# Kernel optimization log

Hardware: AMD Instinct MI355X
Metric: run time of the kernel (lower is better)

Reference implementation:

```python
import jax
import jax.numpy as jnp
from jax import lax

D_MODEL = 1024
BATCH = 8
SEQ = 2048
DEPTH = 2

GRID_W = 64
CTX_LEN = 256
EPS = 1e-6
ROPE_BASE = 10000.0

GLA_HEADS = 4
GLA_DK = 128
GLA_DV = 256
GLA_GATE_RANK = 16
GLA_GATE_NORM = 16.0
GLA_CHUNK = 64
SWA_HEADS = 16
SWA_KV_HEADS = 2
SWA_GROUP = SWA_HEADS // SWA_KV_HEADS
SWA_HEAD_DIM = 64
WINDOW = 128
SWA_BLOCK = 128
MLA_HEADS = 8
MLA_Q_RANK = 384
MLA_KV_RANK = 256
MLA_NOPE = 128
MLA_ROPE = 64
MLA_V = 128
MLA_BLOCK = 128
D_FF = -(-(8 * D_MODEL) // (3 * 256)) * 256

IN_SPLITS = (
    GLA_HEADS * GLA_DK, GLA_HEADS * GLA_DK, GLA_HEADS * GLA_DV, GLA_HEADS * GLA_DV,
    GLA_GATE_RANK, GLA_GATE_RANK,
    SWA_HEADS * SWA_HEAD_DIM, SWA_KV_HEADS * SWA_HEAD_DIM, SWA_KV_HEADS * SWA_HEAD_DIM,
    MLA_Q_RANK, MLA_KV_RANK, MLA_ROPE,
    3 * D_MODEL,
)
D_IN = sum(IN_SPLITS)


def rmsnorm(x, g):
    x32 = x.astype(jnp.float32)
    y = x32 * lax.rsqrt(jnp.mean(x32 * x32, axis=-1, keepdims=True) + EPS)
    return (y * g.astype(jnp.float32)).astype(x.dtype)


def modulate(x, shift, scale):
    return x * (1 + scale) + shift


def split_cols(z):
    out, idx = [], 0
    for n in IN_SPLITS:
        out.append(z[..., idx:idx + n])
        idx += n
    return out


def to_heads(z, n):
    b_, t_, _ = z.shape
    return z.reshape(b_, t_, n, -1).transpose(0, 2, 1, 3)


def from_heads(z):
    b_, n, t_, d = z.shape
    return z.transpose(0, 2, 1, 3).reshape(b_, t_, n * d)


def grid_positions(n_tokens):
    rows = n_tokens // GRID_W
    row = jnp.broadcast_to(jnp.arange(rows, dtype=jnp.int32)[:, None], (rows, GRID_W)).reshape(-1)
    col = jnp.broadcast_to(jnp.arange(GRID_W, dtype=jnp.int32)[None, :], (rows, GRID_W)).reshape(-1)
    return row, col


def rope_1d(x, pos):
    half = x.shape[-1] // 2
    inv = jnp.power(ROPE_BASE, -jnp.arange(half, dtype=jnp.float32) / half)
    ang = pos.astype(jnp.float32)[:, None] * inv[None, :]
    cos, sin = jnp.cos(ang), jnp.sin(ang)
    x1 = x[..., :half].astype(jnp.float32)
    x2 = x[..., half:].astype(jnp.float32)
    return jnp.concatenate([x1 * cos - x2 * sin, x2 * cos + x1 * sin], axis=-1).astype(x.dtype)


def rope_2d(x, row, col):
    h = x.shape[-1] // 2
    return jnp.concatenate([rope_1d(x[..., :h], row), rope_1d(x[..., h:], col)], axis=-1)


def gla_chunked(q, k, v, log_a, s0, strict):
    b_, h_, t_, _ = q.shape
    dv = v.shape[-1]
    n = t_ // GLA_CHUNK
    ch = lambda z: z.astype(jnp.float32).reshape(b_, h_, n, GLA_CHUNK, z.shape[-1])
    q, k, v, log_a = ch(q), ch(k), ch(v), ch(log_a)
    cum = jnp.cumsum(log_a, axis=3)
    last = cum[:, :, :, -1:, :]
    q_dec = q * jnp.exp(cum)
    k_inv = k * jnp.exp(-cum)
    k_end = k * jnp.exp(last - cum)
    mask = jnp.tril(jnp.ones((GLA_CHUNK, GLA_CHUNK), dtype=bool), k=-1 if strict else 0)
    scores = jnp.where(mask, jnp.einsum('bhncd,bhnsd->bhncs', q_dec, k_inv), 0.0)
    o_intra = jnp.einsum('bhncs,bhnsv->bhncv', scores, v)
    kv_add = jnp.einsum('bhnsd,bhnsv->bhndv', k_end, v)
    decay = jnp.exp(last[:, :, :, 0, :])

    def step(state, xs):
        q_c, kv_c, dec_c = xs
        o_c = jnp.einsum('bhcd,bhdv->bhcv', q_c, state)
        return dec_c[..., None] * state + kv_c, o_c

    xs = (jnp.moveaxis(q_dec, 2, 0), jnp.moveaxis(kv_add, 2, 0), jnp.moveaxis(decay, 2, 0))
    s_fin, o_inter = lax.scan(step, s0.astype(jnp.float32), xs)
    o = o_intra + jnp.moveaxis(o_inter, 0, 2)
    return o.reshape(b_, h_, t_, dv), s_fin


def gla_bidir(q, k, v, la_f, la_b, s0_f, s0_b):
    flip = lambda z: jnp.flip(z, axis=2)
    o_f, s_f = gla_chunked(q, k, v, la_f, s0_f, strict=False)
    o_b, s_b = gla_chunked(flip(q), flip(k), flip(v), flip(la_b), s0_b, strict=True)
    return o_f + flip(o_b), s_f, s_b


def sink_attend(q, k, v, mask, sink):
    scale = q.shape[-1] ** -0.5
    s = jnp.einsum('bgrqd,bgkd->bgrqk', q, k, preferred_element_type=jnp.float32) * scale
    s = jnp.where(mask, s, -jnp.inf)
    sk = sink.astype(jnp.float32)[None, :, :, None, None]
    m = jnp.maximum(jnp.max(s, axis=-1, keepdims=True), sk)
    p = jnp.exp(s - m)
    den = jnp.sum(p, axis=-1, keepdims=True) + jnp.exp(sk - m)
    o = jnp.einsum('bgrqk,bgkd->bgrqd', p, v.astype(jnp.float32)) / den
    return o.astype(q.dtype)


def swa_latent(q, k, v, kc, vc, sink):
    b_, g_, r_, t_, d = q.shape
    nb = t_ // SWA_BLOCK
    span = 3 * SWA_BLOCK
    pad = ((0, 0), (0, 0), (SWA_BLOCK, SWA_BLOCK), (0, 0))
    kp, vp = jnp.pad(k, pad), jnp.pad(v, pad)
    off = jnp.arange(span) - SWA_BLOCK
    rel = off[None, :] - jnp.arange(SWA_BLOCK)[:, None]
    ctx_ok = jnp.ones((SWA_BLOCK, kc.shape[2]), dtype=bool)
    q_blocks = jnp.moveaxis(q.reshape(b_, g_, r_, nb, SWA_BLOCK, d), 3, 0)

    def one_block(args):
        i, q_i = args
        start = i * SWA_BLOCK
        k_i = jnp.concatenate([lax.dynamic_slice_in_dim(kp, start, span, axis=2), kc], axis=2)
        v_i = jnp.concatenate([lax.dynamic_slice_in_dim(vp, start, span, axis=2), vc], axis=2)
        key_pos = start + off
        band = (jnp.abs(rel) <= WINDOW) & ((key_pos >= 0) & (key_pos < t_))[None, :]
        return sink_attend(q_i, k_i, v_i, jnp.concatenate([band, ctx_ok], axis=1), sink)

    o = lax.map(one_block, (jnp.arange(nb), q_blocks))
    return jnp.moveaxis(o, 0, 3).reshape(b_, g_, r_, t_, d)


def mla_attend(qn, qr, kn, kr, v):
    b_, h_, t_, _ = qn.shape
    nb = t_ // MLA_BLOCK
    scale = (MLA_NOPE + MLA_ROPE) ** -0.5
    blocks = lambda z: jnp.moveaxis(z.reshape(b_, h_, nb, MLA_BLOCK, z.shape[-1]), 2, 0)

    def one_block(args):
        qn_i, qr_i = args
        s = jnp.einsum('bhqd,bhkd->bhqk', qn_i, kn, preferred_element_type=jnp.float32)
        s = s + jnp.einsum('bhqd,bkd->bhqk', qr_i, kr, preferred_element_type=jnp.float32)
        p = jax.nn.softmax(s * scale, axis=-1)
        return jnp.einsum('bhqk,bhkd->bhqd', p.astype(v.dtype), v)

    o = lax.map(one_block, (blocks(qn), blocks(qr)))
    return jnp.moveaxis(o, 0, 2).reshape(b_, h_, t_, v.shape[-1])


def token_mixer(h, hc, row, col, with_ctx_out, w_in, w_gk_fwd, b_gk_fwd, w_gk_bwd, b_gk_bwd,
                gla_norm, sinks, q_norm, w_q_up, kv_norm, w_kv_up, w_pa, w_pb, w_pc, w_o):
    (qa, ka, va, ga, gkf, gkb, qs, ks, vs, cq, ckv, kr, mg) = split_cols(h @ w_in)
    (qa_c, ka_c, va_c, ga_c, gkf_c, gkb_c, qs_c, ks_c, vs_c, cq_c, ckv_c, kr_c, mg_c) = split_cols(hc @ w_in)

    def gla_prep(q, k, v, gf, gb):
        la_f = jax.nn.log_sigmoid(gf @ w_gk_fwd + b_gk_fwd) / GLA_GATE_NORM
        la_b = jax.nn.log_sigmoid(gb @ w_gk_bwd + b_gk_bwd) / GLA_GATE_NORM
        return (to_heads(q, GLA_HEADS) * GLA_DK ** -0.5, to_heads(k, GLA_HEADS), to_heads(v, GLA_HEADS),
                to_heads(la_f, GLA_HEADS), to_heads(la_b, GLA_HEADS))

    def gla_post(o, g):
        return from_heads(rmsnorm(o, gla_norm)).astype(g.dtype) * jax.nn.silu(g)

    zero = jnp.zeros((hc.shape[0], GLA_HEADS, GLA_DK, GLA_DV), jnp.float32)
    o_a_c, s_f, s_b = gla_bidir(*gla_prep(qa_c, ka_c, va_c, gkf_c, gkb_c), zero, zero)
    o_a, _, _ = gla_bidir(*gla_prep(qa, ka, va, gkf, gkb), s_f, s_b)

    def swa_prep(q, k, v, rotate):
        q, k, v = to_heads(q, SWA_HEADS), to_heads(k, SWA_KV_HEADS), to_heads(v, SWA_KV_HEADS)
        if rotate:
            q, k = rope_2d(q, row, col), rope_2d(k, row, col)
        b_, _, t_, d = q.shape
        return q.reshape(b_, SWA_KV_HEADS, SWA_GROUP, t_, d), k, v

    def swa_post(o):
        b_, g_, r_, t_, d = o.shape
        return from_heads(o.reshape(b_, g_ * r_, t_, d))

    sink = sinks.reshape(SWA_KV_HEADS, SWA_GROUP)
    q_b, k_b, v_b = swa_prep(qs, ks, vs, True)
    q_bc, k_bc, v_bc = swa_prep(qs_c, ks_c, vs_c, False)
    o_b = swa_latent(q_b, k_b, v_b, k_bc, v_bc, sink)

    def mla_prep(cq_, ckv_, kr_, rotate):
        qf = to_heads(rmsnorm(cq_, q_norm) @ w_q_up, MLA_HEADS)
        kvf = to_heads(rmsnorm(ckv_, kv_norm) @ w_kv_up, MLA_HEADS)
        qn_, qr_ = qf[..., :MLA_NOPE], qf[..., MLA_NOPE:]
        kn_, v_ = kvf[..., :MLA_NOPE], kvf[..., MLA_NOPE:]
        if rotate:
            qr_, kr_ = rope_2d(qr_, row, col), rope_2d(kr_, row, col)
        return qn_, qr_, kn_, kr_, v_

    qn, qr, kn, kro, vm = mla_prep(cq, ckv, kr, True)
    qn_c, qr_c, kn_c, kro_c, vm_c = mla_prep(cq_c, ckv_c, kr_c, False)
    o_c = mla_attend(qn, qr, jnp.concatenate([kn, kn_c], axis=2), jnp.concatenate([kro, kro_c], axis=1),
                     jnp.concatenate([vm, vm_c], axis=2))

    def merge(y_a, y_b, y_c, gates):
        g_a, g_b, g_c = jnp.split(jax.nn.sigmoid(gates), 3, axis=-1)
        return (g_a * (y_a @ w_pa) + g_b * (y_b @ w_pb) + g_c * (y_c @ w_pc)) @ w_o

    y = merge(gla_post(o_a, ga), swa_post(o_b), from_heads(o_c), mg)
    if not with_ctx_out:
        return y, None
    l_c = hc.shape[1]
    o_b_c = sink_attend(q_bc, k_bc, v_bc, jnp.ones((l_c, l_c), dtype=bool), sink)
    o_c_c = mla_attend(qn_c, qr_c, kn_c, kro_c, vm_c)
    y_ctx = merge(gla_post(o_a_c, ga_c), swa_post(o_b_c), from_heads(o_c_c), mg_c)
    return y, y_ctx


def swiglu(h, w_in, w_out):
    gate, up = jnp.split(h @ w_in, 2, axis=-1)
    return (jax.nn.silu(gate) * up) @ w_out


def setup_inputs(seed: int = 0) -> dict:
    key = jax.random.key(seed)
    keys = iter(jax.random.split(key, 32))
    f32 = jnp.float32

    def w(shape, fan_in, gain=1.0):
        return jax.random.normal(next(keys), shape, f32) * (gain * fan_in ** -0.5)

    def norm_gain(shape):
        return 1.0 + 0.02 * jax.random.normal(next(keys), shape, f32)

    def small(shape, s):
        return s * jax.random.normal(next(keys), shape, f32)

    L = DEPTH
    return {
        'x': jax.random.normal(next(keys), (BATCH, SEQ, D_MODEL), f32),
# ... rest of the reference not shown
```

## Files before the change

kernel.hip:

```cpp
#include <hip/hip_runtime.h>
#include <hip/hip_cooperative_groups.h>
#include <cstdio>
#include <cstdint>
namespace cg = cooperative_groups;
#define DI __device__ __forceinline__
typedef unsigned short bf16_t;
typedef short bf16x8 __attribute__((ext_vector_type(8)));
typedef short s16x4 __attribute__((ext_vector_type(4)));
typedef float f32x4 __attribute__((ext_vector_type(4)));
typedef unsigned u32x2 __attribute__((ext_vector_type(2)));
typedef unsigned u32x4 __attribute__((ext_vector_type(4)));

constexpr int TT = 2304;
constexpr int BG = 4;
constexpr int NGRP = 2;
constexpr int R = BG * TT;
constexpr int RALL = 8 * TT;
constexpr float LOG2E = 1.4426950408889634f;

constexpr size_t OFF_CTR = 0;
constexpr size_t OFF_MOD = 4096;
constexpr size_t OFF_ROPE = OFF_MOD + 2 * 9 * 6144 * 4;
constexpr size_t OFF_RSQ = OFF_ROPE + 64 * 16 * 8;
constexpr size_t OFF_XBAR = OFF_RSQ + (size_t)2 * R * 4;
// ... 152 lines not shown
      for (int nt = 0; nt < 2; ++nt) fb[nt] = *(const bf16x8*)(base_ + brow + nt * 16 * 128);
#pragma unroll
      for (int mt = 0; mt < 4; ++mt)
#pragma unroll
        for (int nt = 0; nt < 2; ++nt) acc[mt][nt] = MFMA16(fb[nt], fa[mt], acc[mt][nt]);
    }
    if (more2) asm volatile("s_waitcnt vmcnt(5)" ::: "memory"); else asm volatile("s_waitcnt vmcnt(0)" ::: "memory");
    LDS_BARRIER();
    st = st == 2 ? 0 : st + 1;
  }
#undef GN_DMA
}
DI void zero_acc(f32x4 (&acc)[4][4]) {
#pragma unroll
  for (int a = 0; a < 4; ++a)
#pragma unroll
    for (int b = 0; b < 4; ++b) acc[a][b] = (f32x4){0.f, 0.f, 0.f, 0.f};
}

template <bool SWAP>
DI void gemm_tile2(const bf16_t* __restrict__ A, int lda, const bf16_t* __restrict__ Bt, int ldb, int K, unsigned char* lds,
                   f32x4 (&acc0)[4][4], f32x4 (&acc1)[4][4]) {
  const int tid = opaque_tid(), lane = tid & 63, w = tid >> 6, wm = w >> 1, wn = w & 1, l15 = lane & 15, quad = lane >> 4;
  const int lrow = tid >> 3;
  const int lchs = (tid & 7) ^ ((lrow >> 1) & 7);
  const int nk = K >> 6;
  const unsigned voffA = (unsigned)(lrow * lda + lchs * 8) * 2u, voffB = (unsigned)(lrow * ldb + lchs * 8) * 2u;
  const char* Ab = (const char*)A; const char* Bb = (const char*)Bt;
  LAS unsigned char* l3 = (LAS unsigned char*)dyn_lds;
  const int sw0 = ((quad ^ (l15 >> 1)) * 16), sw1 = (((4 + quad) ^ (l15 >> 1)) * 16);
  const int arow = (wm * 64 + l15) * 128, brow = 32768 + (wn * 64 + l15) * 128;
  constexpr int SB = 65536;
#define G2_DMA(KT, ST) do { \
    _Pragma("unroll") for (int i = 0; i < 4; ++i) __builtin_amdgcn_global_load_lds((const unsigned*)(Ab + (size_t)(64 * i * lda + (KT) * 64) * 2 + voffA), \
        (LAS unsigned*)(l3 + (ST) * SB + i * 8192 + w * 1024), 16, 0, 0); \
    _Pragma("unroll") for (int i = 0; i < 4; ++i) __builtin_amdgcn_global_load_lds((const unsigned*)(Bb + (size_t)(64 * i * ldb + (KT) * 64) * 2 + voffB), \
        (LAS unsigned*)(l3 + (ST) * SB + 32768 + i * 8192 + w * 1024), 16, 0, 0); } while (0)
  G2_DMA(0, 0);
  asm volatile("s_waitcnt vmcnt(0)" ::: "memory");
  LDS_BARRIER();
  for (int kt = 0; kt < nk; ++kt) {
    const int st = kt & 1;
    if (kt + 1 < nk) G2_DMA(kt + 1, st ^ 1);
#pragma unroll
    for (int ks = 0; ks < 2; ++ks) {
      const unsigned char* base_ = lds + st * SB + (ks ? sw1 : sw0);
      bf16x8 fa[4], fb0[4], fb1[4];
#pragma unroll
      for (int mt = 0; mt < 4; ++mt) fa[mt] = *(const bf16x8*)(base_ + arow + mt * 16 * 128);
#pragma unroll
      for (int nt = 0; nt < 4; ++nt) fb0[nt] = *(const bf16x8*)(base_ + brow + nt * 16 * 128);
#pragma unroll
      for (int nt = 0; nt < 4; ++nt) fb1[nt] = *(const bf16x8*)(base_ + brow + 128 * 128 + nt * 16 * 128);
#pragma unroll
      for (int mt = 0; mt < 4; ++mt)
#pragma unroll
        for (int nt = 0; nt < 4; ++nt) acc0[mt][nt] = SWAP ? MFMA16(fb0[nt], fa[mt], acc0[mt][nt]) : MFMA16(fa[mt], fb0[nt], acc0[mt][nt]);
#pragma unroll
      for (int mt = 0; mt < 4; ++mt)
#pragma unroll
        for (int nt = 0; nt < 4; ++nt) acc1[mt][nt] = SWAP ? MFMA16(fb1[nt], fa[mt], acc1[mt][nt]) : MFMA16(fa[mt], fb1[nt], acc1[mt][nt]);
    }
    asm volatile("s_waitcnt vmcnt(0)" ::: "memory");
    LDS_BARRIER();
  }
#undef G2_DMA
}


DI bool unit_of(long L, int nM, int nN, int& pm, int& pn);
DI bool unit_order(int i, int nM, int nN, int& pm, int& pn) { return unit_of((long)i * gridDim.x + blockIdx.x, nM, nN, pm, pn); }
DI bool unit_of(long L, int nM, int nN, int& pm, int& pn) {
  const int nwg = nM * nN;
  if (L >= nwg) return false;
  int wgid = (int)L;
  { const int q = nwg / 8, r = nwg % 8, xcd = wgid % 8, off = wgid / 8; wgid = (xcd < r ? xcd * (q + 1) : r * (q + 1) + (xcd - r) * q) + off; }
  const int nig = 8 * nN, gid = wgid / nig, fm = gid * 8, gsz = (nM - fm) < 8 ? (nM - fm) : 8;
  pm = fm + ((wgid % nig) % gsz); pn = (wgid % nig) / gsz;
  return true;
}

DI int colmap(int mode, int n) {
  if (mode == 1) { if (n < 3072) return n; if (n < 3104) return n + 1984; if (n < 5088) return n - 32; return n + 32; }
  if (mode == 2) { if (n < 2816) return (n >> 4) * 32 + (n & 15); const int j = n - 2816; return (j >> 4) * 32 + 16 + (j & 15); }
  return n;
}
DI void convert_wave_tile(const float* __restrict__ src, int K, int N, bf16_t* __restrict__ dst, int mode, const float* __restrict__ kscale,
                          int tile, float* wl, int lane) {
  const int ntn = N >> 4;
  const int tk = tile / ntn, tn = tile - tk * ntn;
  const int k0 = tk * 64, n0 = tn * 16;
  const float* sp = src + (size_t)(k0 + lane) * N + n0;
  const float4 v0 = *(const float4*)(sp), v1 = *(const float4*)(sp + 4), v2 = *(const float4*)(sp + 8), v3 = *(const float4*)(sp + 12);
  const float sc = kscale ? kscale[k0 + lane] : 1.0f;
  float* wr = wl + lane * 17;
  wr[0] = v0.x * sc; wr[1] = v0.y * sc; wr[2] = v0.z * sc; wr[3] = v0.w * sc; wr[4] = v1.x * sc; wr[5] = v1.y * sc; wr[6] = v1.z * sc; wr[7] = v1.w * sc;
  wr[8] = v2.x * sc; wr[9] = v2.y * sc; wr[10] = v2.z * sc; wr[11] = v2.w * sc; wr[12] = v3.x * sc; wr[13] = v3.y * sc; wr[14] = v3.z * sc; wr[15] = v3.w * sc;
  __builtin_amdgcn_fence(__ATOMIC_RELEASE, "wavefront");
  __builtin_amdgcn_wave_barrier();
  __builtin_amdgcn_fence(__ATOMIC_ACQUIRE, "wavefront");
  const int n = lane >> 2, kq = (lane & 3) * 16;
  const int np = colmap(mode, n0 + n);
  u32x4 o0, o1;
#pragma unroll
  for (int j = 0; j < 4; ++j) { o0[j] = pk2(wl[(kq + 2 * j) * 17 + n], wl[(kq + 2 * j + 1) * 17 + n]); o1[j] = pk2(wl[(kq + 8 + 2 * j) * 17 + n], wl[(kq + 9 + 2 * j) * 17 + n]); }
  bf16_t* dp = dst + (size_t)np * K + k0 + kq;
  *(u32x4*)(dp) = o0; *(u32x4*)(dp + 8) = o1;
  __builtin_amdgcn_fence(__ATOMIC_RELEASE, "wavefront");
  __builtin_amdgcn_wave_barrier();
  __builtin_amdgcn_fence(__ATOMIC_ACQUIRE, "wavefront");
}

DI void norm_phase(const Params& p, int l, int which, int b0, int nb, const float* xsrc, const float* csrc, bf16_t* H, bool skipctx) {
  const int tid = opaque_tid(), lane = tid & 63, w = tid >> 6;
  const float* MOD = (const float*)(p.ws + OFF_MOD);
  const float* gain = (which ? p.norm_ffn : p.norm_mix) + l * 1024;
  const int rows = nb * TT;
  for (int r = blockIdx.x * 8 + w; r < rows; r += gridDim.x * 8) {
    const int bl = r / TT, t = r - bl * TT, b = b0 + bl;
    if (t >= 2048 && skipctx) continue;
    const float* src = (t < 2048) ? xsrc + ((size_t)b * 2048 + t) * 1024 : csrc + ((size_t)b * 256 + (t - 2048)) * 1024;
    const float* mrow = MOD + (size_t)(l * 9 + (t < 2048 ? b : 8)) * 6144 + which * 3072;
    float4 v[4]; float ss = 0.f;
#pragma unroll
    for (int i = 0; i < 4; ++i) { v[i] = *(const float4*)(src + lane * 4 + 256 * i); ss += v[i].x * v[i].x + v[i].y * v[i].y + v[i].z * v[i].z + v[i].w * v[i].w; }
#pragma unroll
    for (int o = 32; o >= 1; o >>= 1) ss += shx(ss, lane, o);
    const float rstd = rsqrtf(ss * (1.0f / 1024.0f) + 1e-6f);
#pragma unroll
    for (int i = 0; i < 4; ++i) {
      const int col = lane * 4 + 256 * i;
      const float4 g = *(const float4*)(gain + col), sh = *(const float4*)(mrow + col), sc = *(const float4*)(mrow + 1024 + col);
      f32x4 o;
      o[0] = v[i].x * rstd * g.x * (1.f + sc.x) + sh.x; o[1] = v[i].y * rstd * g.y * (1.f + sc.y) + sh.y;
      o[2] = v[i].z * rstd * g.z * (1.f + sc.z) + sh.z; o[3] = v[i].w * rstd * g.w * (1.f + sc.w) + sh.w;
      *(u32x2*)(H + (size_t)r * 1024 + col) = pk4(o);
    }
  }
}

DI void rope_acc(f32x4 (&acc)[4][4], const float2* __restrict__ rope, int t0  , int l15, int quad) {
#pragma unroll
  for (int mt = 0; mt < 4; ++mt) {
    const int t = t0 + mt * 16 + l15;
    const int prow = t >> 6, pcol = t & 63;
    const float4* rpr = (const float4*)(rope + prow * 16 + quad * 4);
    const float4* rpc = (const float4*)(rope + pcol * 16 + quad * 4);
    const float4 r01 = rpr[0], r23 = rpr[1], c01 = rpc[0], c23 = rpc[1];
#pragma unroll
    for (int i = 0; i < 4; ++i) {
      const float2 cr = i == 0 ? make_float2(r01.x, r01.y) : i == 1 ? make_float2(r01.z, r01.w) : i == 2 ? make_float2(r23.x, r23.y) : make_float2(r23.z, r23.w);
      const float2 cc = i == 0 ? make_float2(c01.x, c01.y) : i == 1 ? make_float2(c01.z, c01.w) : i == 2 ? make_float2(c23.x, c23.y) : make_float2(c23.z, c23.w);
      const float a1 = acc[mt][0][i], a2 = acc[mt][1][i];
      acc[mt][0][i] = a1 * cr.x - a2 * cr.y; acc[mt][1][i] = a2 * cr.x + a1 * cr.y;
      const float b1 = acc[mt][2][i], b2 = acc[mt][3][i];
      acc[mt][2][i] = b1 * cc.x - b2 * cc.y; acc[mt][3][i] = b2 * cc.x + b1 * cc.y;
    }
    asm volatile("" ::: "memory");
  }
}
DI void store_rows_direct(const f32x4 (&acc)[4][4], bf16_t* dst, int ld, int wm, int l15, int quad, float scale) {
#pragma unroll
  for (int mt = 0; mt < 4; ++mt) {
    bf16_t* rp = dst + (size_t)(wm * 64 + mt * 16 + l15) * ld + quad * 4;
#pragma unroll
    for (int nt = 0; nt < 4; ++nt) *(u32x2*)(rp + nt * 16) = pk4(acc[mt][nt] * scale);
// ... 63 lines not shown
      float* rsq = (float*)(p.ws + OFF_RSQ) + (tn < 37 ? 0 : R) + r0;
#pragma unroll
      for (int mt = 0; mt < 4; ++mt) {
        float ss = 0.f;
#pragma unroll
        for (int nt = 0; nt < 4; ++nt) { const f32x4 v = acc[mt][nt]; ss += v[0] * v[0] + v[1] * v[1] + v[2] * v[2] + v[3] * v[3]; }
        ss += shx(ss, lane, 16); ss += shx(ss, lane, 32);
        if (quad == 0) atomicAdd(rsq + wm * 64 + mt * 16 + l15, ss);
      }
      if (tn < 37) stage_rows<4>(acc, lds, (bf16_t*)(act + A_CQ) + (size_t)r0 * 384 + (tn - 34) * 128, 384, 1.0f);
      else stage_rows<4>(acc, lds, (bf16_t*)(act + A_CKV) + (size_t)r0 * 256 + (tn - 37) * 128, 256, 1.0f);
    } else if (tn == 39) {
      if (wn == 0) {
        if (latent) rope_acc(acc, rope, wt0, l15, quad);
        store_rows_direct(acc, (bf16_t*)(act + A_KR) + (size_t)r0 * 64, 64, wm, l15, quad, 1.0f);
      } else {
        float* gkr = (float*)(act + A_GKR);
#pragma unroll
        for (int mt = 0; mt < 4; ++mt)
#pragma unroll
          for (int nt = 0; nt < 2; ++nt)
            *(f32x4*)(gkr + (size_t)(r0 + wm * 64 + mt * 16 + l15) * 32 + nt * 16 + quad * 4) = acc[mt][nt];
      }
    } else {
#pragma unroll
      for (int mt = 0; mt < 4; ++mt)
#pragma unroll
        for (int nt = 0; nt < 4; ++nt) {
          f32x4 v = acc[mt][nt];
          v[0] = fmaxf(sigmoidf_(v[0]), 1e-6f); v[1] = fmaxf(sigmoidf_(v[1]), 1e-6f); v[2] = fmaxf(sigmoidf_(v[2]), 1e-6f); v[3] = fmaxf(sigmoidf_(v[3]), 1e-6f);
          acc[mt][nt] = v;
        }
      stage_rows<4>(acc, lds, (bf16_t*)(act + A_MG) + (size_t)r0 * 3072 + (tn - 40) * 128, 3072, 1.0f);
    }
  }
}
DI void inproj_phase(const Params& p, int g, unsigned char* lds) {
  unsigned char* act = p.ws + OFF_ACT;
  const bf16_t* H = (const bf16_t*)(act + A_H);
  const bf16_t* W = (const bf16_t*)(p.ws + OFF_WM + WM_WIN);
  const int nunits = (R / 256) * 33;
  (void)nunits;
  for (int i_ = 0;; ++i_) {
    int tm, u;
    if (!unit_order(i_, R / 256, 33, tm, u)) break;
    const int r0 = tm * 256;
    if (u < 31) {
      const int tn0 = 2 * (u < 16 ? u : u + 1);
      f32x4 acc0[4][4], acc1[4][4]; zero_acc(acc0); zero_acc(acc1);
      if (tn0 >= 8 && tn0 < 16) gemm_tile2<false>(H + (size_t)r0 * 1024, 1024, W + (size_t)tn0 * 128 * 1024, 1024, 1024, lds, acc0, acc1);
      else gemm_tile2<true>(H + (size_t)r0 * 1024, 1024, W + (size_t)tn0 * 128 * 1024, 1024, 1024, lds, acc0, acc1);
      inproj_epi(p, acc0, tm, tn0, lds);
      inproj_epi(p, acc1, tm, tn0 + 1, lds);
    } else {
      const int tn = u + 1;
      f32x4 acc[4][4]; zero_acc(acc);
      if (tn == 33) gemm_tile<false, false>(H + (size_t)r0 * 1024, 1024, W + (size_t)tn * 128 * 1024, 1024, 1024, lds, acc);
      else gemm_tile<true, false>(H + (size_t)r0 * 1024, 1024, W + (size_t)tn * 128 * 1024, 1024, 1024, lds, acc);
      inproj_epi(p, acc, tm, tn, lds);
    }
  }
}

template <int K>
DI void row_rstd(const bf16_t* __restrict__ A, float* rs, int tid) {
  const int row = tid >> 1, half = tid & 1;
  const bf16_t* ap = A + (size_t)row * K + half * (K / 2);
  float ss = 0.f;
#pragma unroll 4
  for (int c = 0; c < K / 16; ++c) {
    const u32x4 v = *(const u32x4*)(ap + c * 8);
#pragma unroll
    for (int j = 0; j < 4; ++j) { const float a = bflo(v[j]), b = bfhi(v[j]); ss += a * a + b * b; }
  }
  ss += shx(ss, tid & 63, 1);
  if (half == 0) rs[row] = rsqrtf(ss / (float)K + 1e-6f);
}
DI void mlaup_phase(const Params& p, bool last, unsigned char* lds) {
  unsigned char* act = p.ws + OFF_ACT;
  const float2* rope = (const float2*)(p.ws + OFF_ROPE);
  const float* rsq_q = (const float*)(p.ws + OFF_RSQ);
  const float* rsq_kv = rsq_q + R;
  const int nrt_q = last ? BG * 8 : BG * 9;
  const int nq = nrt_q * 12, nkv = (R / 256) * 16;
  const int G_ = gridDim.x, b_ = blockIdx.x;
  for (int id = b_; id < nq; id += G_) {
    const int tid = opaque_tid(), lane = tid & 63, w = tid >> 6, wm = w >> 1, wn = w & 1, l15 = lane & 15, quad = lane >> 4;
    const int rt = id / 12, tn = id - rt * 12;
    const int tm = last ? (rt / 8) * 9 + (rt & 7) : rt;
    const int bl = tm / 9, tt = tm - bl * 9;
    const bool latent = tt < 8;
    const int r0 = tm * 256, t0 = tt * 256;
    const bf16_t* A = (const bf16_t*)(act + A_CQ) + (size_t)r0 * 384;
    f32x4 acc[4][4]; zero_acc(acc);
    gemm_tile<true, false>(A, 384, (const bf16_t*)(p.ws + OFF_WM + WM_WQU) + (size_t)tn * 128 * 384, 384, 384, lds, acc);
    const float sc = 0.07216878364870322f * LOG2E;
#pragma unroll
    for (int mt = 0; mt < 4; ++mt) { const float rv = rsqrtf(rsq_q[r0 + wm * 64 + mt * 16 + l15] * (1.0f / 384.0f) + 1e-6f) * sc;
#pragma unroll
      for (int nt = 0; nt < 4; ++nt) acc[mt][nt] *= rv; }
    const int g64 = tn * 2 + wn;
    if ((g64 % 3) == 2 && latent) rope_acc(acc, rope, t0 + wm * 64, l15, quad);
    stage_rows<4>(acc, lds, (bf16_t*)(act + A_QF) + (size_t)r0 * 1536 + tn * 128, 1536, 1.0f);
    __syncthreads();
  }
  for (int gid = b_ + ((nq - b_ + G_ - 1) / G_) * G_; gid < nq + nkv; gid += G_) {
    const int id = gid - nq;
    const int tid = opaque_tid(), lane = tid & 63, w = tid >> 6, wm = w >> 1, wn = w & 1, l15 = lane & 15, quad = lane >> 4;
    const int tm = id >> 4, tn = id & 15;
    const int bl = tm / 9, tt = tm - bl * 9;
    const int r0 = tm * 256, t0 = tt * 256;
    const bf16_t* A = (const bf16_t*)(act + A_CKV) + (size_t)r0 * 256;
    f32x4 acc[4][4]; zero_acc(acc);
    const bf16_t* W = (const bf16_t*)(p.ws + OFF_WM + WM_WKVU) + (size_t)tn * 128 * 256;
    if (tn & 1) {
      gemm_tile<false, false>(A, 256, W, 256, 256, lds, acc);
#pragma unroll
      for (int mt = 0; mt < 4; ++mt) {
        f32x4 rv = *(const f32x4*)(rsq_kv + r0 + wm * 64 + mt * 16 + quad * 4);
        rv[0] = rsqrtf(rv[0] * (1.0f / 256.0f) + 1e-6f); rv[1] = rsqrtf(rv[1] * (1.0f / 256.0f) + 1e-6f); rv[2] = rsqrtf(rv[2] * (1.0f / 256.0f) + 1e-6f); rv[3] = rsqrtf(rv[3] * (1.0f / 256.0f) + 1e-6f);
#pragma unroll
        for (int nt = 0; nt < 4; ++nt) acc[mt][nt] *= rv;
      }
      stage_cols(acc, lds, (bf16_t*)(act + A_VT) + ((size_t)bl * 1024 + (tn >> 1) * 128) * TT + t0);
    } else {
      gemm_tile<true, false>(A, 256, W, 256, 256, lds, acc);
#pragma unroll
      for (int mt = 0; mt < 4; ++mt) { const float rv = rsqrtf(rsq_kv[r0 + wm * 64 + mt * 16 + l15] * (1.0f / 256.0f) + 1e-6f);
#pragma unroll
        for (int nt = 0; nt < 4; ++nt) acc[mt][nt] *= rv; }
      stage_rows<4>(acc, lds, (bf16_t*)(act + A_KN) + (size_t)r0 * 1024 + (tn >> 1) * 128, 1024, 1.0f);
    }
    __syncthreads();
  }
}

template <int DKS, int NVT, int MT, bool MLA, bool HP = false>
DI void attn_item(const bf16_t* Qp, int ldq, bf16_t* Op, int ldo, const bf16_t* __restrict__ K1, int ldk1,
                  const bf16_t* __restrict__ K2, const bf16_t* __restrict__ Vt, int qrow0  , int qt0  ,
                  int krow0  , int ta0, int ta1, int tb0, int tb1, bool maskwin, bool has_sink, const float* sinkp,
                  unsigned char* lds) {
  constexpr int DK = DKS * 32, DV = NVT * 16, KSTR = DK * 2, KCH = DK / 8, KBYTES = 64 * KSTR, VBYTES = DV * 144, BUFB = KBYTES + VBYTES;
  const int tid = opaque_tid(), lane = tid & 63, w = tid >> 6, l15 = lane & 15, quad = lane >> 4;
  bf16x8 qf[MT][DKS];
#pragma unroll
  for (int mt = 0; mt < MT; ++mt)
#pragma unroll
    for (int ks = 0; ks < DKS; ++ks)
      qf[mt][ks] = *(const bf16x8*)(Qp + (size_t)(qrow0 + (HP ? w * 16 : w * 16 * MT + mt * 16) + l15) * ldq + (HP ? mt * 64 : 0) + ks * 32 + quad * 8);
  f32x4 o[MT][NVT];
  float mrow[MT], lrow[MT];
#pragma unroll
  for (int mt = 0; mt < MT; ++mt) {
    mrow[mt] = has_sink ? sinkp[HP ? mt : 0] * LOG2E : -INFINITY;
    lrow[mt] = (has_sink && quad == 0) ? 1.0f : 0.0f;
#pragma unroll
    for (int nv = 0; nv < NVT; ++nv) o[mt][nv] = (f32x4){0.f, 0.f, 0.f, 0.f};
  }
  const int na = ta1 - ta0, ntl = na + (tb1 - tb0);
  constexpr int NKL = (64 * KCH) / 512;
  constexpr int NVL = (DV * 8) / 512;
  u32x4 rk[NKL], rv[NVL];
#define AT_LOAD(J) do { const int kt_ = (J) < na ? ta0 + (J) : tb0 + ((J) - na); const size_t kr0_ = (size_t)krow0 + (size_t)kt_ * 64; \
    _Pragma("unroll") for (int i = 0; i < NKL; ++i) { const int idx = tid + 512 * i, key = idx / KCH, cc = idx - key * KCH; \
      if (MLA) rk[i] = (cc < 16) ? *(const u32x4*)(K1 + (kr0_ + key) * ldk1 + cc * 8) : *(const u32x4*)(K2 + (kr0_ + key) * 64 + (cc - 16) * 8); \
      else rk[i] = *(const u32x4*)(K1 + (kr0_ + key) * ldk1 + cc * 8); } \
    _Pragma("unroll") for (int i = 0; i < NVL; ++i) { const int idx = tid + 512 * i, dv = idx >> 3, cc = idx & 7; \
      rv[i] = *(const u32x4*)(Vt + (size_t)dv * TT + kt_ * 64 + cc * 8); } } while (0)
#define AT_STORE(BUF) do { unsigned char* ks_ = lds + (BUF) * BUFB; unsigned char* vs_ = ks_ + KBYTES; \
    _Pragma("unroll") for (int i = 0; i < NKL; ++i) { const int idx = tid + 512 * i, key = idx / KCH, cc = idx - key * KCH; \
      *(u32x4*)(ks_ + key * KSTR + (((cc & ~7) | ((cc & 7) ^ ((key >> 1) & 7))) * 16)) = rk[i]; } \
    _Pragma("unroll") for (int i = 0; i < NVL; ++i) { const int idx = tid + 512 * i, dv = idx >> 3, cc = idx & 7; *(u32x4*)(vs_ + dv * 144 + cc * 16) = rv[i]; } } while (0)
  AT_LOAD(0);
  AT_STORE(0);
  if (ntl > 1) AT_LOAD(1);
  LDS_BARRIER();
  const int ksw = (l15 >> 1) & 7;
  for (int j = 0; j < ntl; ++j) {
    const unsigned char* Ks = lds + (j & 1) * BUFB;
    const unsigned char* Vs = Ks + KBYTES;
    const int kt = j < na ? ta0 + j : tb0 + (j - na);
    const bool masked = maskwin && (j < na);
    f32x4 s[MT][4];
#pragma unroll
    for (int mt = 0; mt < MT; ++mt)
#pragma unroll
      for (int nt = 0; nt < 4; ++nt) s[mt][nt] = (f32x4){0.f, 0.f, 0.f, 0.f};
#pragma unroll
    for (int nt = 0; nt < 4; ++nt)
#pragma unroll
      for (int ks = 0; ks < DKS; ++ks) {
        const int cc = ks * 4 + quad;
        const bf16x8 kf = *(const bf16x8*)(Ks + (nt * 16 + l15) * KSTR + (((cc & ~7) | ((cc & 7) ^ ksw)) * 16));
#pragma unroll
        for (int mt = 0; mt < MT; ++mt) s[mt][nt] = MFMA16(kf, qf[mt][ks], s[mt][nt]);
      }
    bf16x8 pb[MT][2];
#pragma unroll
    for (int mt = 0; mt < MT; ++mt) {
      if (masked) {
        const int tq = qt0 + (HP ? w * 16 : w * 16 * MT + mt * 16) + l15;
#pragma unroll
        for (int nt = 0; nt < 4; ++nt)
#pragma unroll
          for (int i = 0; i < 4; ++i) {
            const int d = kt * 64 + nt * 16 + quad * 4 + i - tq;
            if (d > 128 || d < -128) s[mt][nt][i] = -INFINITY;
          }
      }
      float mx = s[mt][0][0];
#pragma unroll
      for (int nt = 0; nt < 4; ++nt)
#pragma unroll
        for (int i = 0; i < 4; ++i) mx = fmaxf(mx, s[mt][nt][i]);
      mx = fmaxf(mx, shx(mx, lane, 16));
      mx = fmaxf(mx, shx(mx, lane, 32));
// ... 420 lines not shown
    const int coff = t64 * 64 + wn * 32;
    const size_t base = ((size_t)b * 256) * 1024 + coff;
    resid_epilogue2(acc, (l == 0 ? p.ctx : XC) + base, XC + base, MOD + (size_t)(l * 9 + 8) * 6144 + 2048 + coff, wm, l15, quad);
  }
}

DI void ffnin_epi(const Params& p, const f32x4 (&acc)[4][4], int r0, int tn, unsigned char* lds) {
  unsigned char* act = p.ws + OFF_ACT;
  f32x4 hv[4][2];
#pragma unroll
  for (int mt = 0; mt < 4; ++mt)
#pragma unroll
    for (int np = 0; np < 2; ++np) {
      const f32x4 gte = acc[mt][2 * np], up = acc[mt][2 * np + 1];
#pragma unroll
      for (int i = 0; i < 4; ++i) hv[mt][np][i] = siluf_(gte[i]) * up[i];
    }
  stage_rows<2>(hv, lds, (bf16_t*)(act + F_HID) + (size_t)r0 * 2816 + tn * 64, 2816, 1.0f);
}
DI void ffnin_phase(const Params& p, bool last, unsigned char* lds) {
  unsigned char* act = p.ws + OFF_ACT;
  const int nrt = last ? 64 : 72;
  const int total = nrt * 22, G_ = gridDim.x;
  const int full = (total / G_) * G_;
  for (int i_ = 0; i_ * G_ < full; ++i_) {
    int rt, tp;
    if (!unit_order(i_, nrt, 22, rt, tp)) break;
    const int tm = last ? (rt / 8) * 9 + (rt & 7) : rt;
    const int r0 = tm * 256;
    f32x4 acc0[4][4], acc1[4][4]; zero_acc(acc0); zero_acc(acc1);
    gemm_tile2<true>((const bf16_t*)(act + F_H2) + (size_t)r0 * 1024, 1024, (const bf16_t*)(act + F_WFI) + (size_t)tp * 256 * 1024, 1024, 1024, lds, acc0, acc1);
    ffnin_epi(p, acc0, r0, 2 * tp, lds);
    ffnin_epi(p, acc1, r0, 2 * tp + 1, lds);
  }
  for (int sidx = blockIdx.x; sidx < 2 * (total - full); sidx += G_) {
    int rt, tp;
    if (!unit_of((long)full + (sidx >> 1), nrt, 22, rt, tp)) break;
    const int tm = last ? (rt / 8) * 9 + (rt & 7) : rt;
    const int r0 = tm * 256, tn = 2 * tp + (sidx & 1);
    f32x4 acc[4][4]; zero_acc(acc);
    gemm_tile<true, false>((const bf16_t*)(act + F_H2) + (size_t)r0 * 1024, 1024, (const bf16_t*)(act + F_WFI) + (size_t)tn * 128 * 1024, 1024, 1024, lds, acc);
    ffnin_epi(p, acc, r0, tn, lds);
  }
}

DI void ffnout_epi(const Params& p, const f32x4 (&acc)[4][4], int l, int tm, int tn) {
  const float* MOD = (const float*)(p.ws + OFF_MOD);
  float* XC = (float*)(p.ws + OFF_XC);
  const int tid = opaque_tid(), lane = tid & 63, w = tid >> 6, wm = w >> 1, wn = w & 1, l15 = lane & 15, quad = lane >> 4;
  const int b = tm / 9, tt = tm - b * 9;
  const int coff = tn * 128 + wn * 64;
  if (tt < 8) {
    const size_t base = ((size_t)b * 2048 + tt * 256) * 1024 + coff;
    resid_epilogue(acc, p.out + base, p.out + base, MOD + (size_t)(l * 9 + b) * 6144 + 5120 + coff, wm, l15, quad);
  } else {
    const size_t base = ((size_t)b * 256) * 1024 + coff;
    resid_epilogue(acc, XC + base, XC + base, MOD + (size_t)(l * 9 + 8) * 6144 + 5120 + coff, wm, l15, quad);
  }
}
DI void ffnout_phase(const Params& p, int l, bool last, unsigned char* lds) {
  unsigned char* act = p.ws + OFF_ACT;
  const int nrt = last ? 64 : 72;
  for (int i_ = 0;; ++i_) {
    int rt, tp;
    if (!unit_order(i_, nrt, 4, rt, tp)) break;
    const int tm = last ? (rt / 8) * 9 + (rt & 7) : rt;
    const int r0 = tm * 256;
    f32x4 acc0[4][4], acc1[4][4]; zero_acc(acc0); zero_acc(acc1);
    gemm_tile2<true>((const bf16_t*)(act + F_HID) + (size_t)r0 * 2816, 2816, (const bf16_t*)(act + F_WFO) + (size_t)tp * 256 * 2816, 2816, 2816, lds, acc0, acc1);
    ffnout_epi(p, acc0, l, tm, 2 * tp);
    ffnout_epi(p, acc1, l, tm, 2 * tp + 1);
  }
}

DI void convert_mixer_weights(const Params& p, int l, unsigned char* lds) {
  unsigned char* wm = p.ws + OFF_WM;
  const int tid = opaque_tid(), lane = tid & 63, w = tid >> 6;
  float* wl = (float*)(lds + w * 4352);
  const int total = 13344;
  for (int id = blockIdx.x * 8 + w; id < total; id += gridDim.x * 8) {
    const float* src; int K, N, mode = 0, rem; bf16_t* dst; const float* ks = nullptr;
    if (id < 8160) { src = p.w_in + (size_t)l * 1024 * 8160; K = 1024; N = 8160; dst = (bf16_t*)(wm + WM_WIN); mode = 1; rem = id; }
    else if (id < 8736) { src = p.w_q_up + (size_t)l * 384 * 1536; K = 384; N = 1536; dst = (bf16_t*)(wm + WM_WQU); ks = p.q_norm + l * 384; rem = id - 8160; }
    else if (id < 9248) { src = p.w_kv_up + (size_t)l * 256 * 2048; K = 256; N = 2048; dst = (bf16_t*)(wm + WM_WKVU); ks = p.kv_norm + l * 256; rem = id - 8736; }
    else if (id < 10272) { src = p.w_pa + (size_t)l * 1024 * 1024; K = 1024; N = 1024; dst = (bf16_t*)(wm + WM_WPA); rem = id - 9248; }
    else if (id < 11296) { src = p.w_pb + (size_t)l * 1024 * 1024; K = 1024; N = 1024; dst = (bf16_t*)(wm + WM_WPB); rem = id - 10272; }
    else if (id < 12320) { src = p.w_pc + (size_t)l * 1024 * 1024; K = 1024; N = 1024; dst = (bf16_t*)(wm + WM_WPC); rem = id - 11296; }
    else { src = p.w_o + (size_t)l * 1024 * 1024; K = 1024; N = 1024; dst = (bf16_t*)(wm + WM_WO); rem = id - 12320; }
    convert_wave_tile(src, K, N, dst, mode, ks, rem, wl, lane);
  }
  if (blockIdx.x == 0) { unsigned* z = (unsigned*)(wm + WM_WIN + (size_t)5088 * 1024 * 2); for (int i = tid; i < 32 * 1024 / 2; i += 512) z[i] = 0u; }
  __syncthreads();
}
DI void convert_ffn_weights(const Params& p, int l, unsigned char* lds) {
  unsigned char* act = p.ws + OFF_ACT;
  const int tid = opaque_tid(), lane = tid & 63, w = tid >> 6;
  float* wl = (float*)(lds + w * 4352);
  const int n1 = 16 * 352, total = n1 + 44 * 64;
  for (int id = blockIdx.x * 8 + w; id < total; id += gridDim.x * 8) {
    if (id < n1) convert_wave_tile(p.w_ffn_in + (size_t)l * 1024 * 5632, 1024, 5632, (bf16_t*)(act + F_WFI), 2, nullptr, id, wl, lane);
    else convert_wave_tile(p.w_ffn_out + (size_t)l * 2816 * 1024, 2816, 1024, (bf16_t*)(act + F_WFO), 0, nullptr, id - n1, wl, lane);
  }
  __syncthreads();
}


#define XB_TMO      128
#define XB_XCNT(j)  (256  + 64 * (j))
#define XB_XSUB(j)  (1280 + 64 * (j))
#define XB_XGEN(j)  (2304 + 64 * (j))
#define XB_TOP      3328
#define XB_TOPGEN   3392
#define XCD_BAR_WORDS 3456
#define XB_SPIN_CAP (1u << 18)
DI unsigned xb_ld(unsigned* p)              { return __hip_atomic_load(p, __ATOMIC_RELAXED, __HIP_MEMORY_SCOPE_AGENT); }
DI unsigned xb_add(unsigned* p, unsigned v) { return __hip_atomic_fetch_add(p, v, __ATOMIC_RELAXED, __HIP_MEMORY_SCOPE_AGENT); }
DI unsigned xb_xcc_id() { return (unsigned)__builtin_amdgcn_s_getreg((3 << 11) | 20) & 0xFu; }
#define XB_SPIN(cond, bar) do { unsigned _sp = 0; while (cond) { __builtin_amdgcn_s_sleep(1); \
    if ((++_sp & 255u) == 0u) { if (xb_ld(&(bar)[XB_TMO])) break; if (_sp > XB_SPIN_CAP) { atomicAdd(&(bar)[XB_TMO], 1u); break; } } } } while (0)
struct XcdBarrier { unsigned* bar; unsigned x; volatile LAS unsigned* st; };
DI XcdBarrier xcd_barrier_post(unsigned* bar, volatile LAS unsigned* st) {
  XcdBarrier b; b.bar = bar; b.x = xb_xcc_id(); b.st = st;
  if (threadIdx.x == 0) (void)xb_add(&bar[XB_XCNT(b.x)], 1u);
  return b;
}
DI void xcd_barrier_complete(unsigned* bar, unsigned x, unsigned& nloc, unsigned& nx) {
  const unsigned G = gridDim.x * gridDim.y * gridDim.z;
  unsigned sum, cnt, mine, sp = 0u;
  for (;;) {
    sum = 0u; cnt = 0u; mine = 0u;
#pragma unroll
    for (unsigned j = 0; j < 16; ++j) { const unsigned c = xb_ld(&bar[XB_XCNT(j)]); sum += c; cnt += (c > 0u) ? 1u : 0u; mine = (j == x) ? c : mine; }
    if (sum == G) break;
    __builtin_amdgcn_s_sleep(1);
    if ((++sp & 255u) == 0u) { if (xb_ld(&bar[XB_TMO])) break; if (sp > XB_SPIN_CAP) { atomicAdd(&bar[XB_TMO], 1u); break; } }
  }
  nloc = mine > 0u ? mine : 1u; nx = cnt > 0u ? cnt : 1u;
}
DI void xcd_barrier(const XcdBarrier& b) {
  asm volatile("s_waitcnt vmcnt(0)" ::: "memory");
  __syncthreads();
  if (threadIdx.x == 0) {
    unsigned* bar = b.bar;
    __builtin_amdgcn_s_waitcnt(0);
    unsigned nloc = b.st[0], nx = b.st[1];
    if (nloc == 0u) { xcd_barrier_complete(bar, b.x, nloc, nx); b.st[0] = nloc; b.st[1] = nx; }
    const unsigned old = xb_add(&bar[XB_XSUB(b.x)], 1u);
    const unsigned gen = old / nloc;
    if (old + 1u == (gen + 1u) * nloc) {
      __builtin_amdgcn_fence(__ATOMIC_RELEASE, "agent");
      asm volatile("s_waitcnt vmcnt(0)" ::: "memory");
      const unsigned og = xb_add(&bar[XB_TOP], 1u);
      const unsigned tg = og / nx;
      if (og + 1u == (tg + 1u) * nx) xb_add(&bar[XB_TOPGEN], 1u);
      else XB_SPIN(xb_ld(&bar[XB_TOPGEN]) == tg, bar);
      __builtin_amdgcn_fence(__ATOMIC_ACQUIRE, "agent");
      xb_add(&bar[XB_XGEN(b.x)], 1u);
      asm volatile("s_waitcnt vmcnt(0)" ::: "memory");
    } else {
      XB_SPIN(xb_ld(&bar[XB_XGEN(b.x)]) == gen, bar);
      __builtin_amdgcn_fence(__ATOMIC_ACQUIRE, "agent");
      asm volatile("s_waitcnt vmcnt(0)" ::: "memory");
    }
  }
  __syncthreads();
}

// ... 150 lines not shown
```

Before: 3.744 ms.

## Widen MLA up-projection tiles to 256 columns and regroup KV weight columns

The MLA q/kv up-projection GEMMs now use the dual-accumulator gemm_tile2 path, so each work item covers 256 output columns and reuses every loaded A tile across two 128-column halves. The kv_up weight conversion gains a column remap (mode 3) that puts all K-nope heads first and all V heads second. K and V then each run as their own uniform loop instead of alternating per tile. This halves the number of work items and the repeated A-tile loads, but each item holds more accumulators (register pressure) and fewer items are available to spread across the grid.

```diff
diff --git a/kernel.hip b/kernel.hip
--- a/kernel.hip
+++ b/kernel.hip
@@ -258,6 +258,7 @@
 
 DI int colmap(int mode, int n) {
   if (mode == 1) { if (n < 3072) return n; if (n < 3104) return n + 1984; if (n < 5088) return n - 32; return n + 32; }
+  if (mode == 3) { return ((n >> 7) & 1) * 1024 + (n >> 8) * 128 + (n & 127); }
   if (mode == 2) { if (n < 2816) return (n >> 4) * 32 + (n & 15); const int j = n - 2816; return (j >> 4) * 32 + 16 + (j & 15); }
   return n;
 }
@@ -487,56 +488,60 @@
   const float* rsq_q = (const float*)(p.ws + OFF_RSQ);
   const float* rsq_kv = rsq_q + R;
   const int nrt_q = last ? BG * 8 : BG * 9;
-  const int nq = nrt_q * 12, nkv = (R / 256) * 16;
+  const int nq2 = nrt_q * 6, nk2 = (R / 256) * 4;
   const int G_ = gridDim.x, b_ = blockIdx.x;
-  for (int id = b_; id < nq; id += G_) {
-    const int tid = opaque_tid(), lane = tid & 63, w = tid >> 6, wm = w >> 1, wn = w & 1, l15 = lane & 15, quad = lane >> 4;
-    const int rt = id / 12, tn = id - rt * 12;
+  for (int id = b_; id < nq2; id += G_) {
+    const int rt = id / 6, tp = id - rt * 6;
     const int tm = last ? (rt / 8) * 9 + (rt & 7) : rt;
     const int bl = tm / 9, tt = tm - bl * 9;
     const bool latent = tt < 8;
     const int r0 = tm * 256, t0 = tt * 256;
-    const bf16_t* A = (const bf16_t*)(act + A_CQ) + (size_t)r0 * 384;
-    f32x4 acc[4][4]; zero_acc(acc);
-    gemm_tile<true, false>(A, 384, (const bf16_t*)(p.ws + OFF_WM + WM_WQU) + (size_t)tn * 128 * 384, 384, 384, lds, acc);
-    const float sc = 0.07216878364870322f * LOG2E;
-#pragma unroll
-    for (int mt = 0; mt < 4; ++mt) { const float rv = rsqrtf(rsq_q[r0 + wm * 64 + mt * 16 + l15] * (1.0f / 384.0f) + 1e-6f) * sc;
-#pragma unroll
-      for (int nt = 0; nt < 4; ++nt) acc[mt][nt] *= rv; }
-    const int g64 = tn * 2 + wn;
-    if ((g64 % 3) == 2 && latent) rope_acc(acc, rope, t0 + wm * 64, l15, quad);
-    stage_rows<4>(acc, lds, (bf16_t*)(act + A_QF) + (size_t)r0 * 1536 + tn * 128, 1536, 1.0f);
-    __syncthreads();
-  }
-  for (int gid = b_ + ((nq - b_ + G_ - 1) / G_) * G_; gid < nq + nkv; gid += G_) {
-    const int id = gid - nq;
-    const int tid = opaque_tid(), lane = tid & 63, w = tid >> 6, wm = w >> 1, wn = w & 1, l15 = lane & 15, quad = lane >> 4;
-    const int tm = id >> 4, tn = id & 15;
+    f32x4 acc0[4][4], acc1[4][4]; zero_acc(acc0); zero_acc(acc1);
+    gemm_tile2<true>((const bf16_t*)(act + A_CQ) + (size_t)r0 * 384, 384, (const bf16_t*)(p.ws + OFF_WM + WM_WQU) + (size_t)tp * 256 * 384, 384, 384, lds, acc0, acc1);
+#define QUP_EPI(ACC, TN) do { \
+      const int tid = opaque_tid(), lane = tid & 63, w = tid >> 6, wm = w >> 1, wn = w & 1, l15 = lane & 15, quad = lane >> 4; \
+      const float sc = 0.07216878364870322f * LOG2E; \
+      _Pragma("unroll") for (int mt = 0; mt < 4; ++mt) { const float rv = rsqrtf(rsq_q[r0 + wm * 64 + mt * 16 + l15] * (1.0f / 384.0f) + 1e-6f) * sc; \
+        _Pragma("unroll") for (int nt = 0; nt < 4; ++nt) ACC[mt][nt] *= rv; } \
+      const int g64 = (TN) * 2 + wn; \
+      if ((g64 % 3) == 2 && latent) rope_acc(ACC, rope, t0 + wm * 64, l15, quad); \
+      stage_rows<4>(ACC, lds, (bf16_t*)(act + A_QF) + (size_t)r0 * 1536 + (TN) * 128, 1536, 1.0f); } while (0)
+    QUP_EPI(acc0, 2 * tp);
+    QUP_EPI(acc1, 2 * tp + 1);
+#undef QUP_EPI
+  }
+  for (int gid = b_ + ((nq2 - b_ + G_ - 1) / G_) * G_; gid < nq2 + nk2; gid += G_) {
+    const int id = gid - nq2;
+    const int tm = id >> 2, tp = id & 3;
+    const int r0 = tm * 256;
+    f32x4 acc0[4][4], acc1[4][4]; zero_acc(acc0); zero_acc(acc1);
+    gemm_tile2<true>((const bf16_t*)(act + A_CKV) + (size_t)r0 * 256, 256, (const bf16_t*)(p.ws + OFF_WM + WM_WKVU) + (size_t)tp * 256 * 256, 256, 256, lds, acc0, acc1);
+#define KUP_EPI(ACC, HEAD) do { \
+      const int tid = opaque_tid(), lane = tid & 63, w = tid >> 6, wm = w >> 1, l15 = lane & 15; \
+      _Pragma("unroll") for (int mt = 0; mt < 4; ++mt) { const float rv = rsqrtf(rsq_kv[r0 + wm * 64 + mt * 16 + l15] * (1.0f / 256.0f) + 1e-6f); \
+        _Pragma("unroll") for (int nt = 0; nt < 4; ++nt) ACC[mt][nt] *= rv; } \
+      stage_rows<4>(ACC, lds, (bf16_t*)(act + A_KN) + (size_t)r0 * 1024 + (HEAD) * 128, 1024, 1.0f); } while (0)
+    KUP_EPI(acc0, 2 * tp);
+    KUP_EPI(acc1, 2 * tp + 1);
+#undef KUP_EPI
+  }
+  for (int gid = b_ + ((nq2 + nk2 - b_ + G_ - 1) / G_) * G_; gid < nq2 + 2 * nk2; gid += G_) {
+    const int id = gid - nq2 - nk2;
+    const int tm = id >> 2, tp = id & 3;
     const int bl = tm / 9, tt = tm - bl * 9;
     const int r0 = tm * 256, t0 = tt * 256;
-    const bf16_t* A = (const bf16_t*)(act + A_CKV) + (size_t)r0 * 256;
-    f32x4 acc[4][4]; zero_acc(acc);
-    const bf16_t* W = (const bf16_t*)(p.ws + OFF_WM + WM_WKVU) + (size_t)tn * 128 * 256;
-    if (tn & 1) {
-      gemm_tile<false, false>(A, 256, W, 256, 256, lds, acc);
-#pragma unroll
-      for (int mt = 0; mt < 4; ++mt) {
-        f32x4 rv = *(const f32x4*)(rsq_kv + r0 + wm * 64 + mt * 16 + quad * 4);
-        rv[0] = rsqrtf(rv[0] * (1.0f / 256.0f) + 1e-6f); rv[1] = rsqrtf(rv[1] * (1.0f / 256.0f) + 1e-6f); rv[2] = rsqrtf(rv[2] * (1.0f / 256.0f) + 1e-6f); rv[3] = rsqrtf(rv[3] * (1.0f / 256.0f) + 1e-6f);
-#pragma unroll
-        for (int nt = 0; nt < 4; ++nt) acc[mt][nt] *= rv;
-      }
-      stage_cols(acc, lds, (bf16_t*)(act + A_VT) + ((size_t)bl * 1024 + (tn >> 1) * 128) * TT + t0);
-    } else {
-      gemm_tile<true, false>(A, 256, W, 256, 256, lds, acc);
-#pragma unroll
-      for (int mt = 0; mt < 4; ++mt) { const float rv = rsqrtf(rsq_kv[r0 + wm * 64 + mt * 16 + l15] * (1.0f / 256.0f) + 1e-6f);
-#pragma unroll
-        for (int nt = 0; nt < 4; ++nt) acc[mt][nt] *= rv; }
-      stage_rows<4>(acc, lds, (bf16_t*)(act + A_KN) + (size_t)r0 * 1024 + (tn >> 1) * 128, 1024, 1.0f);
-    }
-    __syncthreads();
+    f32x4 acc0[4][4], acc1[4][4]; zero_acc(acc0); zero_acc(acc1);
+    gemm_tile2<false>((const bf16_t*)(act + A_CKV) + (size_t)r0 * 256, 256, (const bf16_t*)(p.ws + OFF_WM + WM_WKVU) + (size_t)(1024 + tp * 256) * 256, 256, 256, lds, acc0, acc1);
+#define VUP_EPI(ACC, HEAD) do { \
+      const int tid = opaque_tid(), lane = tid & 63, w = tid >> 6, wm = w >> 1, quad = lane >> 4; \
+      _Pragma("unroll") for (int mt = 0; mt < 4; ++mt) { \
+        f32x4 rv = *(const f32x4*)(rsq_kv + r0 + wm * 64 + mt * 16 + quad * 4); \
+        rv[0] = rsqrtf(rv[0] * (1.0f / 256.0f) + 1e-6f); rv[1] = rsqrtf(rv[1] * (1.0f / 256.0f) + 1e-6f); rv[2] = rsqrtf(rv[2] * (1.0f / 256.0f) + 1e-6f); rv[3] = rsqrtf(rv[3] * (1.0f / 256.0f) + 1e-6f); \
+        _Pragma("unroll") for (int nt = 0; nt < 4; ++nt) ACC[mt][nt] *= rv; } \
+      stage_cols(ACC, lds, (bf16_t*)(act + A_VT) + ((size_t)bl * 1024 + (HEAD) * 128) * TT + t0); } while (0)
+    VUP_EPI(acc0, 2 * tp);
+    VUP_EPI(acc1, 2 * tp + 1);
+#undef VUP_EPI
   }
 }
 
@@ -1123,7 +1128,7 @@
     const float* src; int K, N, mode = 0, rem; bf16_t* dst; const float* ks = nullptr;
     if (id < 8160) { src = p.w_in + (size_t)l * 1024 * 8160; K = 1024; N = 8160; dst = (bf16_t*)(wm + WM_WIN); mode = 1; rem = id; }
     else if (id < 8736) { src = p.w_q_up + (size_t)l * 384 * 1536; K = 384; N = 1536; dst = (bf16_t*)(wm + WM_WQU); ks = p.q_norm + l * 384; rem = id - 8160; }
-    else if (id < 9248) { src = p.w_kv_up + (size_t)l * 256 * 2048; K = 256; N = 2048; dst = (bf16_t*)(wm + WM_WKVU); ks = p.kv_norm + l * 256; rem = id - 8736; }
+    else if (id < 9248) { src = p.w_kv_up + (size_t)l * 256 * 2048; K = 256; N = 2048; dst = (bf16_t*)(wm + WM_WKVU); ks = p.kv_norm + l * 256; mode = 3; rem = id - 8736; }
     else if (id < 10272) { src = p.w_pa + (size_t)l * 1024 * 1024; K = 1024; N = 1024; dst = (bf16_t*)(wm + WM_WPA); rem = id - 9248; }
     else if (id < 11296) { src = p.w_pb + (size_t)l * 1024 * 1024; K = 1024; N = 1024; dst = (bf16_t*)(wm + WM_WPB); rem = id - 10272; }
     else if (id < 12320) { src = p.w_pc + (size_t)l * 1024 * 1024; K = 1024; N = 1024; dst = (bf16_t*)(wm + WM_WPC); rem = id - 11296; }
```

Result: no change. 3.736 ms (-0.2%).
